# Kernel tuning notes

Hardware: AMD Instinct MI355X
Metric: run time of the kernel (lower is better)

Reference implementation:

```python
"""Hybrid streaming-encoder residual block (DEPTH layers, parallel head groups).

Each layer:
  h   = RMSNorm_pre(x)
  p   = h @ w_in  -> columns partitioned into
        [stick-breaking q | k | v | MLA q-latent | MLA kv-latent | MLA shared rotary key]
  o_A = stick-breaking attention (8 heads x 128, no positional encoding, strictly causal)
  o_B = multi-head latent attention (8 heads, low-rank q / kv latents, decoupled rotary key,
        block-causal chunk mask with CHUNK = 64)
  x   = x + RMSNorm_post( concat(RMSNorm(o_A), RMSNorm(o_B)) @ w_o )
  h   = RMSNorm_pre(x)
  u   = causal depthwise conv (width 3) over positions of h @ w_up
  x   = x + RMSNorm_post( (gelu(u_gate) * u_val) @ w_down )

Inputs:  x (BATCH, SEQ, D_MODEL) float32, positions (BATCH, SEQ) int32, per-layer weights
         stacked on a leading DEPTH axis.
Output:  (BATCH, SEQ, D_MODEL).
"""
import jax, jax.numpy as jnp
from jax import lax
import numpy as np

D_MODEL = 2048
BATCH = 4
SEQ = 2048
DEPTH = 1

CHUNK = 64
Q_BLOCK = 128
SB_HEADS = 8
SB_HEAD_DIM = 128
SB_WIDTH = SB_HEADS * SB_HEAD_DIM
MLA_HEADS = 8
MLA_NOPE_DIM = 128
MLA_ROPE_DIM = 64
MLA_V_DIM = 128
MLA_Q_RANK = 512
MLA_KV_RANK = 256
MLA_QK_DIM = MLA_NOPE_DIM + MLA_ROPE_DIM
MLA_WIDTH = MLA_HEADS * MLA_V_DIM
MIX_WIDTH = SB_WIDTH + MLA_WIDTH
IN_COLS = 3 * SB_WIDTH + MLA_Q_RANK + MLA_KV_RANK + MLA_ROPE_DIM
D_FF = 5632
CONV_WIDTH = 3
ROPE_THETA = 10000.0
EPS = 1e-6


def rmsnorm(x, g):
    xf = x.astype(jnp.float32)
    y = xf * lax.rsqrt(jnp.mean(xf * xf, axis=-1, keepdims=True) + EPS)
    return (y * g.astype(jnp.float32)).astype(x.dtype)


def rope_tables(positions):
    half = MLA_ROPE_DIM // 2
    inv_freq = ROPE_THETA ** (-jnp.arange(half, dtype=jnp.float32) / half)
    ang = positions.astype(jnp.float32)[..., None] * inv_freq
    return jnp.cos(ang), jnp.sin(ang)


def apply_rope(x, cos, sin):
    x1, x2 = jnp.split(x.astype(jnp.float32), 2, axis=-1)
    return jnp.concatenate([x1 * cos - x2 * sin, x1 * sin + x2 * cos], axis=-1).astype(x.dtype)


def stick_breaking_attention(q, k, v):
    """q,k,v (B,S,H,D). A[t,s] = sigmoid(z_ts) * prod_{s<j<t} (1 - sigmoid(z_tj)), s < t."""
    S, Dh = q.shape[1], q.shape[-1]
    scale = Dh ** -0.5
    outs = []
    for q0 in range(0, S, Q_BLOCK):
        q_end = q0 + Q_BLOCK
        z = jnp.einsum('bqhd,bkhd->bhqk', q[:, q0:q_end], k[:, :q_end]).astype(jnp.float32) * scale
        t = q0 + jnp.arange(Q_BLOCK)
        s = jnp.arange(q_end)
        mask = s[None, :] < t[:, None]
        log_1m = jnp.where(mask, -jax.nn.softplus(z), 0.0)
        after = lax.cumsum(log_1m, axis=3, reverse=True) - log_1m
        a = jnp.where(mask, jnp.exp(jax.nn.log_sigmoid(z) + after), 0.0)
        outs.append(jnp.einsum('bhqk,bkhd->bqhd', a.astype(v.dtype), v[:, :q_end]))
    return jnp.concatenate(outs, axis=1)


def mla_attention(q_nope, q_rope, k_nope, k_rope, v):
    """q_nope,k_nope (B,S,H,128), q_rope (B,S,H,64), k_rope (B,S,64) shared over heads, v (B,S,H,128)."""
    S = q_nope.shape[1]
    scale = MLA_QK_DIM ** -0.5
    outs = []
    for q0 in range(0, S, Q_BLOCK):
        q_end = q0 + Q_BLOCK
        s_nope = jnp.einsum('bqhd,bkhd->bhqk', q_nope[:, q0:q_end], k_nope[:, :q_end])
        s_rope = jnp.einsum('bqhd,bkd->bhqk', q_rope[:, q0:q_end], k_rope[:, :q_end])
        scores = (s_nope.astype(jnp.float32) + s_rope.astype(jnp.float32)) * scale
        t_chunk = (q0 + jnp.arange(Q_BLOCK)) // CHUNK
        s_chunk = jnp.arange(q_end) // CHUNK
        mask = s_chunk[None, :] <= t_chunk[:, None]
        p = jax.nn.softmax(jnp.where(mask, scores, -jnp.inf), axis=-1)
        outs.append(jnp.einsum('bhqk,bkhd->bqhd', p.astype(v.dtype), v[:, :q_end]))
    return jnp.concatenate(outs, axis=1)


def causal_depthwise_conv(u, w, b):
    S = u.shape[1]
    up = jnp.pad(u, ((0, 0), (CONV_WIDTH - 1, 0), (0, 0)))
    y = up[:, 0:S] * w[0]
    for j in range(1, CONV_WIDTH):
        y = y + up[:, j:j + S] * w[j]
    return y + b


def setup_inputs(seed: int = 0) -> dict:
    key = jax.random.key(seed)
    ks = jax.random.split(key, 20)
    f32 = jnp.float32
    L = DEPTH

    def wt(k, shape, fan_in):
        return jax.random.normal(k, shape, f32) * fan_in ** -0.5

    def gain(k, shape):
        return 1.0 + 0.02 * jax.random.normal(k, shape, f32)

    x = jax.random.normal(ks[0], (BATCH, SEQ, D_MODEL), f32)
    positions = jnp.tile(jnp.arange(SEQ, dtype=jnp.int32)[None, :], (BATCH, 1))
    return {
        "x": x,
        "positions": positions,
        "g_attn_pre": gain(ks[1], (L, D_MODEL)),
        "w_in": wt(ks[2], (L, D_MODEL, IN_COLS), D_MODEL),
        "g_cq": gain(ks[3], (L, MLA_Q_RANK)),
        "w_uq": wt(ks[4], (L, MLA_Q_RANK, MLA_HEADS * MLA_QK_DIM), MLA_Q_RANK),
        "g_ckv": gain(ks[5], (L, MLA_KV_RANK)),
        "w_ukv": wt(ks[6], (L, MLA_KV_RANK, MLA_HEADS * (MLA_NOPE_DIM + MLA_V_DIM)), MLA_KV_RANK),
        "g_out_sb": gain(ks[7], (L, SB_WIDTH)),
        "g_out_mla": gain(ks[8], (L, MLA_WIDTH)),
        "w_o": wt(ks[9], (L, MIX_WIDTH, D_MODEL), MIX_WIDTH),
        "g_attn_post": gain(ks[10], (L, D_MODEL)),
        "g_ffn_pre": gain(ks[11], (L, D_MODEL)),
        "w_up": wt(ks[12], (L, D_MODEL, 2 * D_FF), D_MODEL),
        "conv_w": wt(ks[13], (L, CONV_WIDTH, 2 * D_FF), CONV_WIDTH),
        "conv_b": 0.02 * jax.random.normal(ks[14], (L, 2 * D_FF), f32),
        "w_down": wt(ks[15], (L, D_FF, D_MODEL), D_FF),
        "g_ffn_post": gain(ks[16], (L, D_MODEL)),
    }


def reference(x, positions, g_attn_pre, w_in, g_cq, w_uq, g_ckv, w_ukv, g_out_sb, g_out_mla,
              w_o, g_attn_post, g_ffn_pre, w_up, conv_w, conv_b, w_down, g_ffn_post):
    B, S, _ = x.shape
    cos, sin = rope_tables(positions)
    split_points = np.cumsum([SB_WIDTH, SB_WIDTH, SB_WIDTH, MLA_Q_RANK, MLA_KV_RANK])
    split_points = split_points.tolist()
    for l in range(DEPTH):
        h = rmsnorm(x, g_attn_pre[l])
        proj = h @ w_in[l]
        q_sb, k_sb, v_sb, c_q, c_kv, k_rope = jnp.split(proj, split_points, axis=-1)

        o_sb = stick_breaking_attention(
            q_sb.reshape(B, S, SB_HEADS, SB_HEAD_DIM),
            k_sb.reshape(B, S, SB_HEADS, SB_HEAD_DIM),
            v_sb.reshape(B, S, SB_HEADS, SB_HEAD_DIM)).reshape(B, S, SB_WIDTH)

        q = (rmsnorm(c_q, g_cq[l]) @ w_uq[l]).reshape(B, S, MLA_HEADS, MLA_QK_DIM)
        q_nope, q_rope = jnp.split(q, [MLA_NOPE_DIM], axis=-1)
        q_rope = apply_rope(q_rope, cos[:, :, None, :], sin[:, :, None, :])
        kv = (rmsnorm(c_kv, g_ckv[l]) @ w_ukv[l]).reshape(B, S, MLA_HEADS, MLA_NOPE_DIM + MLA_V_DIM)
        k_nope, v_mla = jnp.split(kv, [MLA_NOPE_DIM], axis=-1)
        k_rope = apply_rope(k_rope, cos, sin)
        o_mla = mla_attention(q_nope, q_rope, k_nope, k_rope, v_mla).reshape(B, S, MLA_WIDTH)

        mixed = jnp.concatenate([rmsnorm(o_sb, g_out_sb[l]), rmsnorm(o_mla, g_out_mla[l])], axis=-1)
        x = x + rmsnorm(mixed @ w_o[l], g_attn_post[l])

        h = rmsnorm(x, g_ffn_pre[l])
        u = causal_depthwise_conv(h @ w_up[l], conv_w[l], conv_b[l])
        gate, val = jnp.split(u, 2, axis=-1)
        y = (jax.nn.gelu(gate, approximate=True) * val) @ w_down[l]
        x = x + rmsnorm(y, g_ffn_post[l])
    return x
```

## Files before the change

### kernel.hip

```cpp
#include <hip/hip_runtime.h>
#include <hip/hip_bf16.h>
#include <hip/hip_cooperative_groups.h>
#include <cstdio>
#include <cstdint>
namespace cg = cooperative_groups;

typedef unsigned short bf16_t;
using bf16x8 = __attribute__((ext_vector_type(8))) short;
using s16x4  = __attribute__((ext_vector_type(4))) short;
using f32x4  = __attribute__((ext_vector_type(4))) float;
using f32x16 = __attribute__((ext_vector_type(16))) float;
using u32x4  = __attribute__((ext_vector_type(4))) unsigned;
using u32x2  = __attribute__((ext_vector_type(2))) unsigned;
using i32x4  = __attribute__((ext_vector_type(4))) int;
#define DEV __device__ __forceinline__
#define LDS_AS __attribute__((address_space(3)))
#define SBAR() __builtin_amdgcn_sched_barrier(0)

constexpr int T_ = 8192, DM = 2048, SEQ = 2048;
constexpr int INC = 3904, INP = 4096, DFF = 5632, DFF2 = 11264;
constexpr float EPS = 1e-6f;
#ifndef PHASES
#define PHASES 0x3ff
#endif
#define PH(k) if constexpr ((PHASES >> (k)) & 1)
constexpr size_t MiB = 1024 * 1024;
constexpr size_t OFF_WIN = 0, OFF_WUQ = 16 * MiB, OFF_WUKV = OFF_WUQ + 3 * MiB / 2, OFF_WO = OFF_WUKV + MiB, OFF_H = OFF_WO + 8 * MiB,
                 OFF_Y = OFF_H + 32 * MiB, OFF_ACT = 0, OFF_WUP = OFF_Y + 32 * MiB, OFF_WDN = OFF_WUP + 44 * MiB, OFF_UP = OFF_WDN + 22 * MiB,
                 OFF_PROJ = OFF_UP, OFF_Q = OFF_UP + 64 * MiB, OFF_KV = OFF_Q + 24 * MiB, OFF_O = OFF_KV + 32 * MiB, OFF_Y2 = OFF_UP,
                 OFF_COS = OFF_UP + 176 * MiB, OFF_SIN = OFF_COS + MiB, OFF_STC = OFF_SIN + MiB, OFF_STO = OFF_STC + MiB / 2,
                 OFF_STY = OFF_STO + MiB / 2, OFF_STY2 = OFF_STY + MiB, OFF_CNT = OFF_STY2 + MiB, WS_END = OFF_CNT + 256;

struct Params {
  const float* x; const int* pos; const float* g_attn_pre; const float* w_in; const float* g_cq; const float* w_uq; const float* g_ckv; const float* w_ukv;
  const float* g_out_sb; const float* g_out_mla; const float* w_o; const float* g_attn_post; const float* g_ffn_pre; const float* w_up; const float* conv_w;
  const float* conv_b; const float* w_down; const float* g_ffn_post; float* out; char* ws;
};

DEV unsigned cvtpk(float lo, float hi) { unsigned r; asm volatile("v_cvt_pk_bf16_f32 %0, %1, %2" : "=v"(r) : "v"(lo), "v"(hi)); return r; }
DEV float bf_lo(unsigned w) { return __uint_as_float(w << 16); }
DEV float bf_hi(unsigned w) { return __uint_as_float(w & 0xffff0000u); }
DEV int crow(int r, int hi) { return (r & 3) + 8 * (r >> 2) + 4 * hi; }
DEV int opaque_tid() { int t = threadIdx.x; asm volatile("" : "+v"(t)); return t; }
DEV float wave_sum(float s) {
  s += __shfl_xor(s, 32); s += __shfl_xor(s, 16); s += __shfl_xor(s, 8); s += __shfl_xor(s, 4); s += __shfl_xor(s, 2); s += __shfl_xor(s, 1); return s;
}

DEV const char* uptr(const void* p) {
  const unsigned long long v = (unsigned long long)p;
  const unsigned lo = __builtin_amdgcn_readfirstlane((unsigned)v), hi = __builtin_amdgcn_readfirstlane((unsigned)(v >> 32));
  return (const char*)(((unsigned long long)hi << 32) | lo);
}
DEV int lds_byte2(int r, int c) { int st = (r >> 4) * 2 + (c >> 5), ob = (r & 15) * 64 + (c & 31) * 2; return st * 1024 + (ob ^ (((ob >> 9) & 1) << 5)); }
DEV void stage_rc2(int b, int& R, int& C) { int st = b >> 10, sb = b & 1023, swz = sb ^ (((sb >> 9) & 1) << 5); R = (st >> 1) * 16 + swz / 64; C = (st & 1) * 32 + (swz % 64) / 2; }

template <int MODE> struct Epi {
  bf16_t* out; int ldo; const float* st_in; float* st_out; const float* cosT; const float* sinT;
  DEV void hook(f32x4 (&acc)[8][4], int rbase, int fr) const {
#pragma unroll
    for (int m = 0; m < 8; ++m) {
      const int row = rbase + m * 16 + fr; const float* sp = st_in + (size_t)row * 16;
      const f32x4 a0 = *(const f32x4*)(sp), a1 = *(const f32x4*)(sp + 4), b0 = *(const f32x4*)(sp + 8), b1 = *(const f32x4*)(sp + 12);
      const float ssb = (a0[0] + a0[1]) + (a0[2] + a0[3]) + (a1[0] + a1[1]) + (a1[2] + a1[3]);
      const float sml = (b0[0] + b0[1]) + (b0[2] + b0[3]) + (b1[0] + b1[1]) + (b1[2] + b1[3]);
      const float ratio = rsqrtf(ssb * (1.f / 1024.f) + EPS) / rsqrtf(sml * (1.f / 1024.f) + EPS);
#pragma unroll
      for (int n = 0; n < 4; ++n) acc[m][n] *= ratio;
      asm volatile("" ::: "memory");
    }
  }
  DEV void operator()(const f32x4 (&acc)[8][4], int rbase, int cbase, int fr, int fq) const {
    const bool do_rope = MODE == 0 ? (cbase == 3840) : (MODE == 1 ? ((cbase % 192) == 128) : false);
    const bool do_stat = MODE == 0 ? (cbase >= 3072 && cbase < 3840) : (MODE == 3 || MODE == 5);
    const int slot = MODE == 0 ? ((cbase - 3072) >> 6) : (cbase >> 6);
    constexpr int SS = MODE == 0 ? 16 : 32;
#pragma unroll
    for (int m = 0; m < 8; ++m) {
      const int row = rbase + m * 16 + fr;
      float rs = 1.f;
      if (MODE == 1) { const float* sp = st_in + (size_t)row * 16; const f32x4 a0 = *(const f32x4*)(sp), a1 = *(const f32x4*)(sp + 4);
        rs = rsqrtf(((a0[0] + a0[1]) + (a0[2] + a0[3]) + (a1[0] + a1[1]) + (a1[2] + a1[3])) * (1.f / 512.f) + EPS); }
      if (MODE == 2) { const f32x4 a0 = *(const f32x4*)(st_in + (size_t)row * 16 + 8); rs = rsqrtf(((a0[0] + a0[1]) + (a0[2] + a0[3])) * (1.f / 256.f) + EPS); }
      if (MODE == 3) { const float* sp = st_in + (size_t)row * 16 + 8; const f32x4 a0 = *(const f32x4*)(sp), a1 = *(const f32x4*)(sp + 4);
        rs = rsqrtf(((a0[0] + a0[1]) + (a0[2] + a0[3]) + (a1[0] + a1[1]) + (a1[2] + a1[3])) * (1.f / 1024.f) + EPS); }
      f32x4 v[4];
#pragma unroll
      for (int n = 0; n < 4; ++n) v[n] = acc[m][n] * rs;
      if (MODE <= 1) {
        if (do_rope) {
          const f32x4 c0 = *(const f32x4*)(cosT + (size_t)row * 32 + fq * 4), c1 = *(const f32x4*)(cosT + (size_t)row * 32 + 16 + fq * 4);
          const f32x4 s0 = *(const f32x4*)(sinT + (size_t)row * 32 + fq * 4), s1 = *(const f32x4*)(sinT + (size_t)row * 32 + 16 + fq * 4);
          const f32x4 x1a = v[0], x2a = v[2], x1b = v[1], x2b = v[3];
          v[0] = x1a * c0 - x2a * s0; v[2] = x1a * s0 + x2a * c0; v[1] = x1b * c1 - x2b * s1; v[3] = x1b * s1 + x2b * c1;
        }
      }
      if (MODE == 0 || MODE == 3 || MODE == 5) {
        if (do_stat) {
          float s = 0.f;
#pragma unroll
          for (int n = 0; n < 4; ++n) s += (v[n][0] * v[n][0] + v[n][1] * v[n][1]) + (v[n][2] * v[n][2] + v[n][3] * v[n][3]);
          s += __shfl_xor(s, 16); s += __shfl_xor(s, 32);
          *(float*)((char*)uptr(st_out) + (unsigned)(row * SS + slot) * 4u) = s;
        }
      }
      char* ob = (char*)uptr(out); const unsigned oo = (unsigned)(row * ldo + cbase + fq * 4) * 2u;
#pragma unroll
      for (int n = 0; n < 4; ++n) { u32x2 w; w[0] = cvtpk(v[n][0], v[n][1]); w[1] = cvtpk(v[n][2], v[n][3]); *(u32x2*)(ob + oo + n * 32) = w; }
      asm volatile("" ::: "memory");
    }
  }
};

template <int MODE>
DEV void gemm_phase(char* shm, const bf16_t* __restrict__ A, int lda, const bf16_t* __restrict__ Bt, int K, int nN, const Epi<MODE>& epi) {
  constexpr int TILE_B = 32768, STAGE_B = 65536;
  const int tid = opaque_tid(), wid = tid >> 6, lane = tid & 63, wr = wid >> 2, wc = wid & 3, fr = lane & 15, fq = lane >> 4;
  unsigned oA[4], oB[4];
#pragma unroll
  for (int i = 0; i < 4; ++i) { int R, C; stage_rc2(wid * 1024 + i * 8192 + lane * 16, R, C); oA[i] = (unsigned)(R * lda + C) * 2u; oB[i] = (unsigned)(R * K + C) * 2u; }
  const int nt = K >> 6, nUnits = 32 * nN;
  LDS_AS char* lshm = (LDS_AS char*)shm;
#define G_SA(b) (shm + (b) * STAGE_B)
#define G_SB(b) (shm + (b) * STAGE_B + TILE_B)
#define G_STAGE(buf, kt) do { const char* a_ = uptr(Ab + (kt) * 64); const char* b_ = uptr(Bb + (kt) * 64); _Pragma("unroll") for (int i = 0; i < 4; ++i) { \
      __builtin_amdgcn_global_load_lds((const unsigned*)(a_ + oA[i]), (LDS_AS unsigned*)(lshm + (buf) * STAGE_B + wid * 1024 + i * 8192), 16, 0, 0); \
      __builtin_amdgcn_global_load_lds((const unsigned*)(b_ + oB[i]), (LDS_AS unsigned*)(lshm + (buf) * STAGE_B + TILE_B + wid * 1024 + i * 8192), 16, 0, 0); } } while (0)
#define G_KSTEP(buf, ks) do { bf16x8 At[8], Bf[4]; \
      _Pragma("unroll") for (int m = 0; m < 8; ++m) At[m] = *(const bf16x8*)(G_SA(buf) + lds_byte2(wr * 128 + m * 16 + fr, (ks) * 32 + fq * 8)); \
      _Pragma("unroll") for (int n = 0; n < 4; ++n) Bf[n] = *(const bf16x8*)(G_SB(buf) + lds_byte2(wc * 64 + n * 16 + fr, (ks) * 32 + fq * 8)); \
      _Pragma("unroll") for (int m = 0; m < 8; ++m) _Pragma("unroll") for (int n = 0; n < 4; ++n) \
        acc[m][n] = __builtin_amdgcn_mfma_f32_16x16x32_bf16(Bf[n], At[m], acc[m][n], 0, 0, 0); SBAR(); } while (0)
  for (int u = blockIdx.x; u < nUnits; u += gridDim.x) {
    const int pm = (u & 15) + 16 * (u / (16 * nN)), pn = (u >> 4) % nN;
    const bf16_t* Ab = A + (size_t)pm * 256 * lda; const bf16_t* Bb = Bt + (size_t)pn * 256 * K;
    f32x4 acc[8][4];
#pragma unroll
    for (int m = 0; m < 8; ++m)
#pragma unroll
      for (int n = 0; n < 4; ++n) acc[m][n] = (f32x4){0.f, 0.f, 0.f, 0.f};
    G_STAGE(0, 0); asm volatile("s_waitcnt vmcnt(0)" ::: "memory"); __syncthreads();
    for (int t = 0; t < nt; ++t) {
      const int cur = t & 1;
      if (t + 1 < nt) G_STAGE(cur ^ 1, t + 1);
      if (MODE == 3) { if (t == 16) { const int t2 = opaque_tid(); epi.hook(acc, pm * 256 + ((t2 >> 8) & 1) * 128, t2 & 15); } }
      G_KSTEP(cur, 0); G_KSTEP(cur, 1);
      asm volatile("s_waitcnt vmcnt(0)" ::: "memory"); __syncthreads();
    }
    { const int t2 = opaque_tid(); epi(acc, pm * 256 + ((t2 >> 8) & 1) * 128, pn * 256 + ((t2 >> 6) & 3) * 64, t2 & 15, (t2 >> 4) & 3); }
  }
#undef G_SA
#undef G_SB
#undef G_STAGE
#undef G_KSTEP
}

DEV int v_st(int k, int c) { const int kk = (k & ~0xC) | ((k & 4) << 1) | ((k & 8) >> 1); return ((kk >> 3) * 4 + (c >> 5)) * 512 + ((kk & 7) * 32 + (c & 31)) * 2; }
DEV int v_rd_base(int lane) { return ((lane & 3) << 3) | (((lane >> 2) & 3) << 6) | (((lane >> 4) & 1) << 5) | (((lane >> 5) & 1) << 8); }
constexpr int v_rd_off(int d0, int ks, int half) { return d0 * 512 + ks * 4096 + half * 2048; }
template <int OFF> DEV s16x4 tr_read(int vb) { s16x4 r; asm volatile("ds_read_b64_tr_b16 %0, %1 offset:%2" : "=&v"(r) : "v"(vb), "i"(OFF) : "memory"); return r; }
template <int D0> DEV void pv_one(f32x16& od, int vb, bf16x8 pa0, bf16x8 pa1, bf16x8 pa2, bf16x8 pa3) {
  const s16x4 l0 = tr_read<v_rd_off(D0, 0, 0)>(vb), h0 = tr_read<v_rd_off(D0, 0, 1)>(vb), l1 = tr_read<v_rd_off(D0, 1, 0)>(vb), h1 = tr_read<v_rd_off(D0, 1, 1)>(vb);
  const s16x4 l2 = tr_read<v_rd_off(D0, 2, 0)>(vb), h2 = tr_read<v_rd_off(D0, 2, 1)>(vb), l3 = tr_read<v_rd_off(D0, 3, 0)>(vb), h3 = tr_read<v_rd_off(D0, 3, 1)>(vb);
  asm volatile("s_waitcnt lgkmcnt(0)" ::: "memory"); SBAR();
// ... 58 lines not shown
  const int sr = tid >> 4, sc = (tid & 15) * 8, vst0 = v_st(sr, sc), vst1 = v_st(32 + sr, sc), krr = tid >> 3, krc = (tid & 7) * 8;
  const int vb0 = (int)(unsigned)(uintptr_t)(lds + SHMK) + v_rd_base(lane);
  bf16x8 ks0, ks1, vs0, vs1, kx;
#define A_LOAD(jt) do { const int kt0_ = (jt) * 64; \
    ks0 = *(const bf16x8*)(Kb + (size_t)(kt0_ + sr) * ldk + sc); ks1 = *(const bf16x8*)(Kb + (size_t)(kt0_ + 32 + sr) * ldk + sc); \
    vs0 = *(const bf16x8*)(Vb + (size_t)(kt0_ + sr) * ldv + sc); vs1 = *(const bf16x8*)(Vb + (size_t)(kt0_ + 32 + sr) * ldv + sc); \
    if (MLA) kx = *(const bf16x8*)(Krb + (size_t)(kt0_ + krr) * ldkr + krc); SBAR(); } while (0)
#define A_WRITE(b) do { char* base_ = lds + (b) * BUF; \
    *(bf16x8*)(base_ + KSWZ(sr, sc * 2)) = ks0; *(bf16x8*)(base_ + KSWZ(32 + sr, sc * 2)) = ks1; \
    *(bf16x8*)(base_ + SHMK + vst0) = vs0; *(bf16x8*)(base_ + SHMK + vst1) = vs1; \
    if (MLA) *(bf16x8*)(base_ + KSWZ(krr, (128 + krc) * 2)) = kx; } while (0)
  A_LOAD(NT - 1); A_WRITE(0); A_LOAD(NT - 2); __syncthreads();
  for (int i = 0; i < NT; ++i) {
    const int jt = NT - 1 - i, cur = i & 1;
    if (i + 1 < NT) A_WRITE(cur ^ 1);
    if (i + 2 < NT) A_LOAD(jt - 2);
    if (jt <= jmax) {
      const char* Kl = lds + cur * BUF;
      f32x16 p0, p1;
#pragma unroll
      for (int r = 0; r < 16; ++r) { p0[r] = 0.f; p1[r] = 0.f; }
#pragma unroll
      for (int d0 = 0; d0 < ND; ++d0) {
        const int cb = (d0 * 16 + hi * 8) * 2;
        const bf16x8 b0 = *(const bf16x8*)(Kl + KSWZ(r32, cb));
        const bf16x8 b1 = *(const bf16x8*)(Kl + KSWZ(32 + r32, cb));
        p0 = __builtin_amdgcn_mfma_f32_32x32x16_bf16(b0, qr[d0], p0, 0, 0, 0);
        p1 = __builtin_amdgcn_mfma_f32_32x32x16_bf16(b1, qr[d0], p1, 0, 0, 0);
      }
      if (MLA) {
        constexpr float C2 = 0.07216878364870323f * 1.4426950408889634f;
        float pmax = p0[0];
// ... 12 lines not shown
          ps = __uint_as_float(rr[0]) + __uint_as_float(rr[1]); }
        l_reg = l_reg * alpha + ps;
        if (__any(alpha < 1.f)) {
          if (hi == 0) al_l[r32] = alpha;
          asm volatile("s_waitcnt lgkmcnt(0)" ::: "memory");
#pragma unroll
          for (int r = 0; r < 16; ++r) { const float a = al_l[crow(r, hi)];
#pragma unroll
            for (int d = 0; d < 4; ++d) o[d][r] *= a; }
        }
      } else {
        sb_tile(p0, p1, carry, jt == jmax, jt * 64, qrow, hi);
      }
      bf16x8 pa0, pa1, pa2, pa3;
      PK4(p0, 0, pa0); PK4(p0, 8, pa1); PK4(p1, 0, pa2); PK4(p1, 8, pa3);
      const int vb = vb0 + cur * BUF;
      pv_one<0>(o[0], vb, pa0, pa1, pa2, pa3); pv_one<1>(o[1], vb, pa0, pa1, pa2, pa3); pv_one<2>(o[2], vb, pa0, pa1, pa2, pa3); pv_one<3>(o[3], vb, pa0, pa1, pa2, pa3);
    }
    __syncthreads();
  }
  if (MLA) {
    if (hi == 0) li_l[r32] = l_reg;
    asm volatile("s_waitcnt lgkmcnt(0)" ::: "memory");
#pragma unroll
    for (int r = 0; r < 16; ++r) { const float rl = 1.f / li_l[crow(r, hi)];
#pragma unroll
      for (int d = 0; d < 4; ++d) o[d][r] *= rl; }
  }
#pragma unroll
  for (int r = 0; r < 16; ++r) {
// ... 27 lines not shown
#pragma unroll
    for (int j = 0; j < 4; ++j) w[j] = cvtpk(tile[(kh + 8 * q + 2 * j) * 257 + n], tile[(kh + 8 * q + 2 * j + 1) * 257 + n]);
    *(u32x4*)(dst + (size_t)(n0 + n) * K + k0 + kh + 8 * q) = w;
  }
  __syncthreads();
}

DEV float gelu_tanh(float x) {
  const float u = x + 0.044715f * x * x * x;
  return x * __builtin_amdgcn_rcpf(1.f + __builtin_amdgcn_exp2f(-2.302208198f * u));
}

__global__ void __launch_bounds__(512, 2) fwd_kernel(Params p) {
  __shared__ __attribute__((aligned(1024))) char shm[131072];
  __shared__ int s_unit;
  cg::grid_group grid = cg::this_grid();
  const int bid = blockIdx.x, nblk = gridDim.x;
  char* ws = p.ws;
  bf16_t* WIN = (bf16_t*)(ws + OFF_WIN); bf16_t* WUQ = (bf16_t*)(ws + OFF_WUQ); bf16_t* WUKV = (bf16_t*)(ws + OFF_WUKV); bf16_t* WO = (bf16_t*)(ws + OFF_WO);
  bf16_t* H = (bf16_t*)(ws + OFF_H); bf16_t* Y = (bf16_t*)(ws + OFF_Y); bf16_t* ACT = (bf16_t*)(ws + OFF_ACT); bf16_t* WUP = (bf16_t*)(ws + OFF_WUP);
  bf16_t* WDN = (bf16_t*)(ws + OFF_WDN); bf16_t* UP = (bf16_t*)(ws + OFF_UP); bf16_t* PROJ = (bf16_t*)(ws + OFF_PROJ); bf16_t* Q = (bf16_t*)(ws + OFF_Q);
  bf16_t* KV = (bf16_t*)(ws + OFF_KV); bf16_t* O = (bf16_t*)(ws + OFF_O); bf16_t* Y2 = (bf16_t*)(ws + OFF_Y2);
  float* COS = (float*)(ws + OFF_COS); float* SIN = (float*)(ws + OFF_SIN); float* STC = (float*)(ws + OFF_STC); float* STO = (float*)(ws + OFF_STO);
  float* STY = (float*)(ws + OFF_STY); float* STY2 = (float*)(ws + OFF_STY2); unsigned* CNT = (unsigned*)(ws + OFF_CNT);

  PH(0) {
    const int tid = opaque_tid(), wid = tid >> 6, lane = tid & 63;
    if (bid == 0 && tid == 0) *CNT = 0u;
    for (int ti = bid; ti < 2960; ti += nblk) {
      const float* src; bf16_t* dst; const float* g = nullptr; int K, N, ntn, loc;
      if (ti < 512) { src = p.w_in; dst = WIN; K = 2048; N = INC; ntn = 16; loc = ti; }
      else if (ti < 560) { src = p.w_uq; dst = WUQ; g = p.g_cq; K = 512; N = 1536; ntn = 6; loc = ti - 512; }
      else if (ti < 592) { src = p.w_ukv; dst = WUKV; g = p.g_ckv; K = 256; N = 2048; ntn = 8; loc = ti - 560; }
      else if (ti < 848) { src = p.w_o; dst = WO; K = 2048; N = 2048; ntn = 8; loc = ti - 592; }
      else if (ti < 2256) { src = p.w_up; dst = WUP; K = 2048; N = DFF2; ntn = 44; loc = ti - 848; }
      else { src = p.w_down; dst = WDN; K = DFF; N = 2048; ntn = 8; loc = ti - 2256; }
      const int kt = loc / ntn, ntile = loc % ntn;
      if (ti >= 592 && ti < 848) g = (kt < 16) ? p.g_out_sb : (p.g_out_mla - 1024);
      transpose_tile(shm, src, dst, g, K, N, kt, ntile);
    }
    for (int i = 0; i < 4; ++i) {
      const int t = bid * 8 + wid + i * 2048;
      if (t < T_) {
// ... 3 lines not shown
        ss = wave_sum(ss); const float r = rsqrtf(ss * (1.f / 2048.f) + EPS);
#pragma unroll
        for (int j = 0; j < 8; ++j) { const f32x4 g4 = *(const f32x4*)(p.g_attn_pre + j * 256 + lane * 4); const f32x4 y = v[j] * r * g4;
          u32x2 w; w[0] = cvtpk(y[0], y[1]); w[1] = cvtpk(y[2], y[3]); *(u32x2*)(H + (size_t)t * DM + j * 256 + lane * 4) = w; }
      }
    }
    for (int idx = bid * 512 + tid; idx < T_ * 32; idx += nblk * 512) {
      const int t = idx >> 5, fi = idx & 31;
      const float inv = exp2f(-(float)fi * (13.287712379549449f / 32.f));
      const float ang = (float)p.pos[t] * inv;
      double rev = (double)ang * 0.15915494309189535; rev -= floor(rev);
      const float rf = (float)rev;
      COS[idx] = __builtin_amdgcn_cosf(rf); SIN[idx] = __builtin_amdgcn_sinf(rf);
    }
  }
  grid.sync();
  PH(1) { Epi<0> e; e.out = PROJ; e.ldo = INP; e.st_in = nullptr; e.st_out = STC; e.cosT = COS; e.sinT = SIN;
    gemm_phase<0>(shm, H, DM, WIN, 2048, 16, e); }
  grid.sync();
  PH(2) { Epi<1> e; e.out = Q; e.ldo = 1536; e.st_in = STC; e.st_out = nullptr; e.cosT = COS; e.sinT = SIN;
    gemm_phase<1>(shm, PROJ + 3072, INP, WUQ, 512, 6, e);
    Epi<2> e2; e2.out = KV; e2.ldo = 2048; e2.st_in = STC; e2.st_out = nullptr; e2.cosT = nullptr; e2.sinT = nullptr;
    gemm_phase<2>(shm, PROJ + 3584, INP, WUKV, 256, 8, e2); }
  grid.sync();
  PH(3) for (;;) {
    const int tid = opaque_tid();
    if (tid == 0) s_unit = (int)atomicAdd(CNT, 1u);
    __syncthreads();
    const int u = s_unit;
    __syncthreads();
    if (u >= 512) break;
    const int qb = 7 - (u >> 6), idx = u & 63, mla = idx >> 5, b = (idx & 31) >> 3, h = idx & 7;
    const size_t r0 = (size_t)b * SEQ;
    if (mla) attn_unit<true>(shm, Q + r0 * 1536 + h * 192, 1536, KV + r0 * 2048 + h * 256, 2048, PROJ + r0 * INP + 3840, INP, KV + r0 * 2048 + h * 256 + 128, 2048,
                             O + r0 * 2048 + 1024 + h * 128, 2048, STO + r0 * 16 + 8 + h, qb);
    else attn_unit<false>(shm, PROJ + r0 * INP + h * 128, INP, PROJ + r0 * INP + 1024 + h * 128, INP, nullptr, 0, PROJ + r0 * INP + 2048 + h * 128, INP,
                          O + r0 * 2048 + h * 128, 2048, STO + r0 * 16 + h, qb);
  }
  grid.sync();
  PH(4) { Epi<3> e; e.out = Y; e.ldo = 2048; e.st_in = STO; e.st_out = STY; e.cosT = nullptr; e.sinT = nullptr;
    gemm_phase<3>(shm, O, 2048, WO, 2048, 8, e); }
  grid.sync();
  PH(5) for (int i = 0; i < 4; ++i) {
    const int tid = opaque_tid(), wid = tid >> 6, lane = tid & 63;
    const int t = bid * 8 + wid + i * 2048;
    if (t < T_) {
      float s = STY[(size_t)t * 32 + (lane & 31)];
      s += __shfl_xor(s, 16); s += __shfl_xor(s, 8); s += __shfl_xor(s, 4); s += __shfl_xor(s, 2); s += __shfl_xor(s, 1);
      const float r = rsqrtf(s * (1.f / 2048.f) + EPS);
      f32x4 x1[4][2]; float ss = 0.f;
#pragma unroll
      for (int j = 0; j < 4; ++j) {
        const int c = j * 512 + lane * 8;
        const u32x4 yw = *(const u32x4*)(Y + (size_t)t * DM + c);
        const f32x4 xa = *(const f32x4*)(p.x + (size_t)t * DM + c), xb = *(const f32x4*)(p.x + (size_t)t * DM + c + 4);
        const f32x4 ga = *(const f32x4*)(p.g_attn_post + c), gb = *(const f32x4*)(p.g_attn_post + c + 4);
        const f32x4 ya = {bf_lo(yw[0]), bf_hi(yw[0]), bf_lo(yw[1]), bf_hi(yw[1])}, yb = {bf_lo(yw[2]), bf_hi(yw[2]), bf_lo(yw[3]), bf_hi(yw[3])};
// ... 1 lines not shown
        *(f32x4*)(p.out + (size_t)t * DM + c) = x1[j][0]; *(f32x4*)(p.out + (size_t)t * DM + c + 4) = x1[j][1];
#pragma unroll
        for (int q = 0; q < 2; ++q) ss += (x1[j][q][0] * x1[j][q][0] + x1[j][q][1] * x1[j][q][1]) + (x1[j][q][2] * x1[j][q][2] + x1[j][q][3] * x1[j][q][3]);
      }
      ss = wave_sum(ss); const float r2 = rsqrtf(ss * (1.f / 2048.f) + EPS);
#pragma unroll
      for (int j = 0; j < 4; ++j) {
        const int c = j * 512 + lane * 8;
        const f32x4 ga = *(const f32x4*)(p.g_ffn_pre + c), gb = *(const f32x4*)(p.g_ffn_pre + c + 4);
        const f32x4 ha = x1[j][0] * r2 * ga, hb = x1[j][1] * r2 * gb;
        u32x4 w; w[0] = cvtpk(ha[0], ha[1]); w[1] = cvtpk(ha[2], ha[3]); w[2] = cvtpk(hb[0], hb[1]); w[3] = cvtpk(hb[2], hb[3]);
        *(u32x4*)(H + (size_t)t * DM + c) = w;
      }
    }
  }
  grid.sync();
  PH(6) { Epi<4> e; e.out = UP; e.ldo = DFF2; e.st_in = nullptr; e.st_out = nullptr; e.cosT = nullptr; e.sinT = nullptr;
    gemm_phase<4>(shm, H, DM, WUP, 2048, 44, e); }
  grid.sync();
  PH(7) for (int task = bid * 512 + opaque_tid(); task < 512 * 704; task += nblk * 512) {
    const int chunk = task / 704, oct = task - chunk * 704, c = oct * 8, t0 = chunk * 16;
    f32x4 wg[3][2], wv[3][2], bg[2], bv[2];
#pragma unroll
    for (int j = 0; j < 3; ++j)
#pragma unroll
      for (int q = 0; q < 2; ++q) { wg[j][q] = *(const f32x4*)(p.conv_w + (size_t)j * DFF2 + c + q * 4); wv[j][q] = *(const f32x4*)(p.conv_w + (size_t)j * DFF2 + DFF + c + q * 4); }
#pragma unroll
    for (int q = 0; q < 2; ++q) { bg[q] = *(const f32x4*)(p.conv_b + c + q * 4); bv[q] = *(const f32x4*)(p.conv_b + DFF + c + q * 4); }
    u32x4 g2 = {0u, 0u, 0u, 0u}, g1 = g2, v2 = g2, v1 = g2;
    if ((t0 & (SEQ - 1)) != 0) {
      g2 = *(const u32x4*)(UP + (size_t)(t0 - 2) * DFF2 + c); g1 = *(const u32x4*)(UP + (size_t)(t0 - 1) * DFF2 + c);
      v2 = *(const u32x4*)(UP + (size_t)(t0 - 2) * DFF2 + DFF + c); v1 = *(const u32x4*)(UP + (size_t)(t0 - 1) * DFF2 + DFF + c);
    }
#pragma unroll 4
// ... 1 lines not shown
      const u32x4 g0 = *(const u32x4*)(UP + (size_t)(t0 + r) * DFF2 + c), v0 = *(const u32x4*)(UP + (size_t)(t0 + r) * DFF2 + DFF + c);
      u32x4 w;
#pragma unroll
      for (int q = 0; q < 4; ++q) {
        const int hq = q >> 1, e0 = (q & 1) * 2;
        const float ug0 = wg[0][hq][e0] * bf_lo(g2[q]) + wg[1][hq][e0] * bf_lo(g1[q]) + wg[2][hq][e0] * bf_lo(g0[q]) + bg[hq][e0];
        const float ug1 = wg[0][hq][e0 + 1] * bf_hi(g2[q]) + wg[1][hq][e0 + 1] * bf_hi(g1[q]) + wg[2][hq][e0 + 1] * bf_hi(g0[q]) + bg[hq][e0 + 1];
        const float uv0 = wv[0][hq][e0] * bf_lo(v2[q]) + wv[1][hq][e0] * bf_lo(v1[q]) + wv[2][hq][e0] * bf_lo(v0[q]) + bv[hq][e0];
        const float uv1 = wv[0][hq][e0 + 1] * bf_hi(v2[q]) + wv[1][hq][e0 + 1] * bf_hi(v1[q]) + wv[2][hq][e0 + 1] * bf_hi(v0[q]) + bv[hq][e0 + 1];
        w[q] = cvtpk(gelu_tanh(ug0) * uv0, gelu_tanh(ug1) * uv1);
      }
      *(u32x4*)(ACT + (size_t)(t0 + r) * DFF + c) = w;
      g2 = g1; g1 = g0; v2 = v1; v1 = v0;
    }
  }
  grid.sync();
  PH(8) { Epi<5> e; e.out = Y2; e.ldo = 2048; e.st_in = nullptr; e.st_out = STY2; e.cosT = nullptr; e.sinT = nullptr;
    gemm_phase<5>(shm, ACT, DFF, WDN, DFF, 8, e); }
  grid.sync();
  PH(9) for (int i = 0; i < 4; ++i) {
    const int tid = opaque_tid(), wid = tid >> 6, lane = tid & 63;
    const int t = bid * 8 + wid + i * 2048;
    if (t < T_) {
      float s = STY2[(size_t)t * 32 + (lane & 31)];
      s += __shfl_xor(s, 16); s += __shfl_xor(s, 8); s += __shfl_xor(s, 4); s += __shfl_xor(s, 2); s += __shfl_xor(s, 1);
      const float r = rsqrtf(s * (1.f / 2048.f) + EPS);
#pragma unroll
      for (int j = 0; j < 4; ++j) {
        const int c = j * 512 + lane * 8;
        const u32x4 yw = *(const u32x4*)(Y2 + (size_t)t * DM + c);
        const f32x4 xa = *(const f32x4*)(p.out + (size_t)t * DM + c), xb = *(const f32x4*)(p.out + (size_t)t * DM + c + 4);
        const f32x4 ga = *(const f32x4*)(p.g_ffn_post + c), gb = *(const f32x4*)(p.g_ffn_post + c + 4);
        const f32x4 ya = {bf_lo(yw[0]), bf_hi(yw[0]), bf_lo(yw[1]), bf_hi(yw[1])}, yb = {bf_lo(yw[2]), bf_hi(yw[2]), bf_lo(yw[3]), bf_hi(yw[3])};
        *(f32x4*)(p.out + (size_t)t * DM + c) = xa + ya * r * ga; *(f32x4*)(p.out + (size_t)t * DM + c + 4) = xb + yb * r * gb;
// ... 6 lines not shown
  if (n_in != 18 || ws_size < WS_END) { fprintf(stderr, "kernel_launch: unexpected n_in %d / ws_size %zu (need %zu)\n", n_in, ws_size, (size_t)WS_END); return; }
  static int grid_blocks = 0;
  if (!grid_blocks) {
    int dev = 0, cus = 0, per_cu = 0;
    (void)hipGetDevice(&dev);
    (void)hipDeviceGetAttribute(&cus, hipDeviceAttributeMultiprocessorCount, dev);
    (void)hipOccupancyMaxActiveBlocksPerMultiprocessor(&per_cu, fwd_kernel, 512, 0);
    if (per_cu < 1) per_cu = 1;
    grid_blocks = cus;
  }
  Params p{};
  p.x = (const float*)d_in[0]; p.pos = (const int*)d_in[1]; p.g_attn_pre = (const float*)d_in[2]; p.w_in = (const float*)d_in[3]; p.g_cq = (const float*)d_in[4];
  p.w_uq = (const float*)d_in[5]; p.g_ckv = (const float*)d_in[6]; p.w_ukv = (const float*)d_in[7]; p.g_out_sb = (const float*)d_in[8]; p.g_out_mla = (const float*)d_in[9];
  p.w_o = (const float*)d_in[10]; p.g_attn_post = (const float*)d_in[11]; p.g_ffn_pre = (const float*)d_in[12]; p.w_up = (const float*)d_in[13]; p.conv_w = (const float*)d_in[14];
  p.conv_b = (const float*)d_in[15]; p.w_down = (const float*)d_in[16]; p.g_ffn_post = (const float*)d_in[17]; p.out = (float*)d_out; p.ws = (char*)d_ws;
  void* args[] = {&p};
  hipError_t e = hipLaunchCooperativeKernel((void*)fwd_kernel, dim3(grid_blocks), dim3(512), args, 0, stream);
  if (e != hipSuccess) fprintf(stderr, "cooperative launch failed: %s (grid %d)\n", hipGetErrorString(e), grid_blocks);
}
```

Baseline: 1.780 ms.

## Replace grid.sync with hierarchical XCD-aware barrier and trim GEMM/attention overheads

Swaps every cooperative-groups grid sync for a custom two-level barrier that first gathers blocks per XCD and then across XCDs, with a spin timeout. The counters are zeroed by a memset before each launch. It also precomputes the per-row norm scales for the output-projection GEMM into shared memory once per tile instead of reloading them per fragment. LDS fragment addresses are hoisted into fixed base offsets, and stores use explicit global address-space pointers. In the attention loop the next K/V load is moved after the QK compute. The aim is lower barrier latency and less redundant address and stat work, at the cost of a hand-rolled barrier whose correctness depends on the atomics and the timeout fallback, plus an extra memset launch.

```diff
diff --git a/kernel.hip b/kernel.hip
--- a/kernel.hip
+++ b/kernel.hip
@@ -15,6 +15,7 @@
 using i32x4  = __attribute__((ext_vector_type(4))) int;
 #define DEV __device__ __forceinline__
 #define LDS_AS __attribute__((address_space(3)))
+#define GLB_AS __attribute__((address_space(1)))
 #define SBAR() __builtin_amdgcn_sched_barrier(0)
 
 constexpr int T_ = 8192, DM = 2048, SEQ = 2048;
@@ -23,13 +24,17 @@
 #ifndef PHASES
 #define PHASES 0x3ff
 #endif
-#define PH(k) if constexpr ((PHASES >> (k)) & 1)
+#ifndef REPMASK
+#define REPMASK 0
+#endif
+#define EXTRA_SYNC 0
+#define PH(k) if constexpr ((PHASES >> (k)) & 1) for (int rep_ = 0; rep_ < 1 + ((REPMASK >> (k)) & 1); ++rep_)
 constexpr size_t MiB = 1024 * 1024;
 constexpr size_t OFF_WIN = 0, OFF_WUQ = 16 * MiB, OFF_WUKV = OFF_WUQ + 3 * MiB / 2, OFF_WO = OFF_WUKV + MiB, OFF_H = OFF_WO + 8 * MiB,
                  OFF_Y = OFF_H + 32 * MiB, OFF_ACT = 0, OFF_WUP = OFF_Y + 32 * MiB, OFF_WDN = OFF_WUP + 44 * MiB, OFF_UP = OFF_WDN + 22 * MiB,
                  OFF_PROJ = OFF_UP, OFF_Q = OFF_UP + 64 * MiB, OFF_KV = OFF_Q + 24 * MiB, OFF_O = OFF_KV + 32 * MiB, OFF_Y2 = OFF_UP,
                  OFF_COS = OFF_UP + 176 * MiB, OFF_SIN = OFF_COS + MiB, OFF_STC = OFF_SIN + MiB, OFF_STO = OFF_STC + MiB / 2,
-                 OFF_STY = OFF_STO + MiB / 2, OFF_STY2 = OFF_STY + MiB, OFF_CNT = OFF_STY2 + MiB, WS_END = OFF_CNT + 256;
+                 OFF_STY = OFF_STO + MiB / 2, OFF_STY2 = OFF_STY + MiB, OFF_CNT = OFF_STY2 + MiB, WS_END = OFF_CNT + 16384;
 
 struct Params {
   const float* x; const int* pos; const float* g_attn_pre; const float* w_in; const float* g_cq; const float* w_uq; const float* g_ckv; const float* w_ukv;
@@ -51,25 +56,92 @@
   const unsigned lo = __builtin_amdgcn_readfirstlane((unsigned)v), hi = __builtin_amdgcn_readfirstlane((unsigned)(v >> 32));
   return (const char*)(((unsigned long long)hi << 32) | lo);
 }
+
+#define XB_TMO      128
+#define XB_XCNT(j)  (256  + 64 * (j))
+#define XB_XSUB(j)  (1280 + 64 * (j))
+#define XB_XGEN(j)  (2304 + 64 * (j))
+#define XB_TOP      3328
+#define XB_TOPGEN   3392
+#define XB_QCNT     3456
+#define XCD_BAR_WORDS 3520
+#define XB_SPIN_CAP (1u << 18)
+DEV unsigned xb_ld(unsigned* p)              { return __hip_atomic_load(p, __ATOMIC_RELAXED, __HIP_MEMORY_SCOPE_AGENT); }
+DEV unsigned xb_add(unsigned* p, unsigned v) { return __hip_atomic_fetch_add(p, v, __ATOMIC_RELAXED, __HIP_MEMORY_SCOPE_AGENT); }
+DEV unsigned xb_xcc_id() { return (unsigned)__builtin_amdgcn_s_getreg((3 << 11) | 20) & 0xFu; }
+#define XB_SPIN(cond, bar) do { unsigned _sp = 0; while (cond) { __builtin_amdgcn_s_sleep(1); \
+    if ((++_sp & 255u) == 0u) { if (xb_ld(&(bar)[XB_TMO])) break; if (_sp > XB_SPIN_CAP) { atomicAdd(&(bar)[XB_TMO], 1u); break; } } } } while (0)
+struct XcdBarrier { unsigned* bar; unsigned x; volatile LDS_AS unsigned* st; };
+DEV XcdBarrier xcd_barrier_post(unsigned* bar, volatile LDS_AS unsigned* st) {
+  XcdBarrier b; b.bar = bar; b.x = xb_xcc_id(); b.st = st;
+  if (threadIdx.x == 0) (void)xb_add(&bar[XB_XCNT(b.x)], 1u);
+  return b;
+}
+DEV void xcd_barrier_complete(unsigned* bar, unsigned x, unsigned& nloc, unsigned& nx) {
+  const unsigned G = gridDim.x * gridDim.y * gridDim.z;
+  unsigned sum, cnt, mine, sp = 0u;
+  for (;;) {
+    sum = 0u; cnt = 0u; mine = 0u;
+#pragma unroll
+    for (unsigned j = 0; j < 16; ++j) { const unsigned c = xb_ld(&bar[XB_XCNT(j)]); sum += c; cnt += (c > 0u) ? 1u : 0u; mine = (j == x) ? c : mine; }
+    if (sum == G) break;
+    __builtin_amdgcn_s_sleep(1);
+    if ((++sp & 255u) == 0u) { if (xb_ld(&bar[XB_TMO])) break; if (sp > XB_SPIN_CAP) { atomicAdd(&bar[XB_TMO], 1u); break; } }
+  }
+  nloc = mine > 0u ? mine : 1u; nx = cnt > 0u ? cnt : 1u;
+}
+DEV void xcd_barrier(const XcdBarrier& b) {
+  asm volatile("s_waitcnt vmcnt(0)" ::: "memory");
+  __syncthreads();
+  if (threadIdx.x == 0) {
+    unsigned* bar = b.bar;
+    __builtin_amdgcn_s_waitcnt(0);
+    unsigned nloc = b.st[0], nx = b.st[1];
+    if (nloc == 0u) { xcd_barrier_complete(bar, b.x, nloc, nx); b.st[0] = nloc; b.st[1] = nx; }
+    const unsigned old = xb_add(&bar[XB_XSUB(b.x)], 1u);
+    const unsigned gen = old / nloc;
+    if (old + 1u == (gen + 1u) * nloc) {
+      __builtin_amdgcn_fence(__ATOMIC_RELEASE, "agent");
+      asm volatile("s_waitcnt vmcnt(0)" ::: "memory");
+      const unsigned og = xb_add(&bar[XB_TOP], 1u);
+      const unsigned tg = og / nx;
+      if (og + 1u == (tg + 1u) * nx) xb_add(&bar[XB_TOPGEN], 1u);
+      else XB_SPIN(xb_ld(&bar[XB_TOPGEN]) == tg, bar);
+      __builtin_amdgcn_fence(__ATOMIC_ACQUIRE, "agent");
+      xb_add(&bar[XB_XGEN(b.x)], 1u);
+      asm volatile("s_waitcnt vmcnt(0)" ::: "memory");
+    } else {
+      XB_SPIN(xb_ld(&bar[XB_XGEN(b.x)]) == gen, bar);
+      __builtin_amdgcn_fence(__ATOMIC_ACQUIRE, "agent");
+      asm volatile("s_waitcnt vmcnt(0)" ::: "memory");
+    }
+  }
+  __syncthreads();
+}
 DEV int lds_byte2(int r, int c) { int st = (r >> 4) * 2 + (c >> 5), ob = (r & 15) * 64 + (c & 31) * 2; return st * 1024 + (ob ^ (((ob >> 9) & 1) << 5)); }
 DEV void stage_rc2(int b, int& R, int& C) { int st = b >> 10, sb = b & 1023, swz = sb ^ (((sb >> 9) & 1) << 5); R = (st >> 1) * 16 + swz / 64; C = (st & 1) * 32 + (swz % 64) / 2; }
 
 template <int MODE> struct Epi {
   bf16_t* out; int ldo; const float* st_in; float* st_out; const float* cosT; const float* sinT;
-  DEV void hook(f32x4 (&acc)[8][4], int rbase, int fr) const {
-#pragma unroll
-    for (int m = 0; m < 8; ++m) {
-      const int row = rbase + m * 16 + fr; const float* sp = st_in + (size_t)row * 16;
+  DEV void prep(float* rsc, int row0, int tid) const {
+    if (tid < 256) {
+      const float* sp = st_in + (size_t)(row0 + tid) * 16;
       const f32x4 a0 = *(const f32x4*)(sp), a1 = *(const f32x4*)(sp + 4), b0 = *(const f32x4*)(sp + 8), b1 = *(const f32x4*)(sp + 12);
       const float ssb = (a0[0] + a0[1]) + (a0[2] + a0[3]) + (a1[0] + a1[1]) + (a1[2] + a1[3]);
       const float sml = (b0[0] + b0[1]) + (b0[2] + b0[3]) + (b1[0] + b1[1]) + (b1[2] + b1[3]);
-      const float ratio = rsqrtf(ssb * (1.f / 1024.f) + EPS) / rsqrtf(sml * (1.f / 1024.f) + EPS);
+      const float rsb = rsqrtf(ssb * (1.f / 1024.f) + EPS), rml = rsqrtf(sml * (1.f / 1024.f) + EPS);
+      rsc[tid] = rsb / rml; rsc[256 + tid] = rml;
+    }
+  }
+  DEV void hook(f32x4 (&acc)[8][4], const float* rsc, int rloc, int fr) const {
+#pragma unroll
+    for (int m = 0; m < 8; ++m) {
+      const float ratio = rsc[rloc + m * 16 + fr];
 #pragma unroll
       for (int n = 0; n < 4; ++n) acc[m][n] *= ratio;
-      asm volatile("" ::: "memory");
-    }
-  }
-  DEV void operator()(const f32x4 (&acc)[8][4], int rbase, int cbase, int fr, int fq) const {
+    }
+  }
+  DEV void operator()(const f32x4 (&acc)[8][4], int rbase, int cbase, int fr, int fq, const float* rsc) const {
     const bool do_rope = MODE == 0 ? (cbase == 3840) : (MODE == 1 ? ((cbase % 192) == 128) : false);
     const bool do_stat = MODE == 0 ? (cbase >= 3072 && cbase < 3840) : (MODE == 3 || MODE == 5);
     const int slot = MODE == 0 ? ((cbase - 3072) >> 6) : (cbase >> 6);
@@ -81,8 +153,7 @@
       if (MODE == 1) { const float* sp = st_in + (size_t)row * 16; const f32x4 a0 = *(const f32x4*)(sp), a1 = *(const f32x4*)(sp + 4);
         rs = rsqrtf(((a0[0] + a0[1]) + (a0[2] + a0[3]) + (a1[0] + a1[1]) + (a1[2] + a1[3])) * (1.f / 512.f) + EPS); }
       if (MODE == 2) { const f32x4 a0 = *(const f32x4*)(st_in + (size_t)row * 16 + 8); rs = rsqrtf(((a0[0] + a0[1]) + (a0[2] + a0[3])) * (1.f / 256.f) + EPS); }
-      if (MODE == 3) { const float* sp = st_in + (size_t)row * 16 + 8; const f32x4 a0 = *(const f32x4*)(sp), a1 = *(const f32x4*)(sp + 4);
-        rs = rsqrtf(((a0[0] + a0[1]) + (a0[2] + a0[3]) + (a1[0] + a1[1]) + (a1[2] + a1[3])) * (1.f / 1024.f) + EPS); }
+      if (MODE == 3) rs = rsc[256 + (row & 255)];
       f32x4 v[4];
 #pragma unroll
       for (int n = 0; n < 4; ++n) v[n] = acc[m][n] * rs;
@@ -100,19 +171,19 @@
 #pragma unroll
           for (int n = 0; n < 4; ++n) s += (v[n][0] * v[n][0] + v[n][1] * v[n][1]) + (v[n][2] * v[n][2] + v[n][3] * v[n][3]);
           s += __shfl_xor(s, 16); s += __shfl_xor(s, 32);
-          *(float*)((char*)uptr(st_out) + (unsigned)(row * SS + slot) * 4u) = s;
+          *(GLB_AS float*)((GLB_AS char*)uptr(st_out) + (unsigned)(row * SS + slot) * 4u) = s;
         }
       }
-      char* ob = (char*)uptr(out); const unsigned oo = (unsigned)(row * ldo + cbase + fq * 4) * 2u;
-#pragma unroll
-      for (int n = 0; n < 4; ++n) { u32x2 w; w[0] = cvtpk(v[n][0], v[n][1]); w[1] = cvtpk(v[n][2], v[n][3]); *(u32x2*)(ob + oo + n * 32) = w; }
+      GLB_AS char* ob = (GLB_AS char*)uptr(out); const unsigned oo = (unsigned)(row * ldo + cbase + fq * 4) * 2u;
+#pragma unroll
+      for (int n = 0; n < 4; ++n) { u32x2 w; w[0] = cvtpk(v[n][0], v[n][1]); w[1] = cvtpk(v[n][2], v[n][3]); *(GLB_AS u32x2*)(ob + oo + n * 32) = w; }
       asm volatile("" ::: "memory");
     }
   }
 };
 
 template <int MODE>
-DEV void gemm_phase(char* shm, const bf16_t* __restrict__ A, int lda, const bf16_t* __restrict__ Bt, int K, int nN, const Epi<MODE>& epi) {
+DEV void gemm_phase(char* shm, float* rowsc, const bf16_t* __restrict__ A, int lda, const bf16_t* __restrict__ Bt, int K, int nN, const Epi<MODE>& epi) {
   constexpr int TILE_B = 32768, STAGE_B = 65536;
   const int tid = opaque_tid(), wid = tid >> 6, lane = tid & 63, wr = wid >> 2, wc = wid & 3, fr = lane & 15, fq = lane >> 4;
   unsigned oA[4], oB[4];
@@ -126,12 +197,16 @@
       __builtin_amdgcn_global_load_lds((const unsigned*)(a_ + oA[i]), (LDS_AS unsigned*)(lshm + (buf) * STAGE_B + wid * 1024 + i * 8192), 16, 0, 0); \
       __builtin_amdgcn_global_load_lds((const unsigned*)(b_ + oB[i]), (LDS_AS unsigned*)(lshm + (buf) * STAGE_B + TILE_B + wid * 1024 + i * 8192), 16, 0, 0); } } while (0)
 #define G_KSTEP(buf, ks) do { bf16x8 At[8], Bf[4]; \
-      _Pragma("unroll") for (int m = 0; m < 8; ++m) At[m] = *(const bf16x8*)(G_SA(buf) + lds_byte2(wr * 128 + m * 16 + fr, (ks) * 32 + fq * 8)); \
-      _Pragma("unroll") for (int n = 0; n < 4; ++n) Bf[n] = *(const bf16x8*)(G_SB(buf) + lds_byte2(wc * 64 + n * 16 + fr, (ks) * 32 + fq * 8)); \
+      _Pragma("unroll") for (int m = 0; m < 8; ++m) At[m] = *(const LDS_AS bf16x8*)(lshm + (buf) * STAGE_B + aoff + m * 2048 + (ks) * 1024); \
+      _Pragma("unroll") for (int n = 0; n < 4; ++n) Bf[n] = *(const LDS_AS bf16x8*)(lshm + (buf) * STAGE_B + TILE_B + boff + n * 2048 + (ks) * 1024); \
       _Pragma("unroll") for (int m = 0; m < 8; ++m) _Pragma("unroll") for (int n = 0; n < 4; ++n) \
         acc[m][n] = __builtin_amdgcn_mfma_f32_16x16x32_bf16(Bf[n], At[m], acc[m][n], 0, 0, 0); SBAR(); } while (0)
-  for (int u = blockIdx.x; u < nUnits; u += gridDim.x) {
+  const int aoff = lds_byte2(wr * 128 + fr, fq * 8), boff = lds_byte2(wc * 64 + fr, fq * 8);
+  int ui = 0;
+  for (int u = blockIdx.x; u < nUnits; u += gridDim.x, ++ui) {
     const int pm = (u & 15) + 16 * (u / (16 * nN)), pn = (u >> 4) % nN;
+    float* rsc = rowsc + (ui & 1) * 512;
+    if (MODE == 3) epi.prep(rsc, pm * 256, tid);
     const bf16_t* Ab = A + (size_t)pm * 256 * lda; const bf16_t* Bb = Bt + (size_t)pn * 256 * K;
     f32x4 acc[8][4];
 #pragma unroll
@@ -142,11 +217,11 @@
     for (int t = 0; t < nt; ++t) {
       const int cur = t & 1;
       if (t + 1 < nt) G_STAGE(cur ^ 1, t + 1);
-      if (MODE == 3) { if (t == 16) { const int t2 = opaque_tid(); epi.hook(acc, pm * 256 + ((t2 >> 8) & 1) * 128, t2 & 15); } }
+      if (MODE == 3) { if (t == 16) { const int t2 = opaque_tid(); epi.hook(acc, rsc, ((t2 >> 8) & 1) * 128, t2 & 15); } }
       G_KSTEP(cur, 0); G_KSTEP(cur, 1);
       asm volatile("s_waitcnt vmcnt(0)" ::: "memory"); __syncthreads();
     }
-    { const int t2 = opaque_tid(); epi(acc, pm * 256 + ((t2 >> 8) & 1) * 128, pn * 256 + ((t2 >> 6) & 3) * 64, t2 & 15, (t2 >> 4) & 3); }
+    { const int t2 = opaque_tid(); epi(acc, pm * 256 + ((t2 >> 8) & 1) * 128, pn * 256 + ((t2 >> 6) & 3) * 64, t2 & 15, (t2 >> 4) & 3, rsc); }
   }
 #undef G_SA
 #undef G_SB
@@ -235,8 +310,8 @@
   for (int i = 0; i < NT; ++i) {
     const int jt = NT - 1 - i, cur = i & 1;
     if (i + 1 < NT) A_WRITE(cur ^ 1);
-    if (i + 2 < NT) A_LOAD(jt - 2);
-    if (jt <= jmax) {
+    if (jt > jmax) { if (i + 2 < NT) A_LOAD(jt - 2); }
+    else {
       const char* Kl = lds + cur * BUF;
       f32x16 p0, p1;
 #pragma unroll
@@ -279,6 +354,7 @@
       }
       bf16x8 pa0, pa1, pa2, pa3;
       PK4(p0, 0, pa0); PK4(p0, 8, pa1); PK4(p1, 0, pa2); PK4(p1, 8, pa3);
+      if (i + 2 < NT) A_LOAD(jt - 2);
       const int vb = vb0 + cur * BUF;
       pv_one<0>(o[0], vb, pa0, pa1, pa2, pa3); pv_one<1>(o[1], vb, pa0, pa1, pa2, pa3); pv_one<2>(o[2], vb, pa0, pa1, pa2, pa3); pv_one<3>(o[3], vb, pa0, pa1, pa2, pa3);
     }
@@ -336,7 +412,14 @@
 __global__ void __launch_bounds__(512, 2) fwd_kernel(Params p) {
   __shared__ __attribute__((aligned(1024))) char shm[131072];
   __shared__ int s_unit;
+  __shared__ float rowsc[1024];
+  __shared__ uint4 xb_words;
   cg::grid_group grid = cg::this_grid();
+  if (threadIdx.x == 0) xb_words = make_uint4(0u, 0u, 0u, 0u);
+  __syncthreads();
+  unsigned* BAR = (unsigned*)(p.ws + OFF_CNT);
+  const XcdBarrier xb = xcd_barrier_post(BAR, (volatile LDS_AS unsigned*)&xb_words);
+  if (p.ws == nullptr) grid.sync();
   const int bid = blockIdx.x, nblk = gridDim.x;
   char* ws = p.ws;
   bf16_t* WIN = (bf16_t*)(ws + OFF_WIN); bf16_t* WUQ = (bf16_t*)(ws + OFF_WUQ); bf16_t* WUKV = (bf16_t*)(ws + OFF_WUKV); bf16_t* WO = (bf16_t*)(ws + OFF_WO);
@@ -344,11 +427,10 @@
   bf16_t* WDN = (bf16_t*)(ws + OFF_WDN); bf16_t* UP = (bf16_t*)(ws + OFF_UP); bf16_t* PROJ = (bf16_t*)(ws + OFF_PROJ); bf16_t* Q = (bf16_t*)(ws + OFF_Q);
   bf16_t* KV = (bf16_t*)(ws + OFF_KV); bf16_t* O = (bf16_t*)(ws + OFF_O); bf16_t* Y2 = (bf16_t*)(ws + OFF_Y2);
   float* COS = (float*)(ws + OFF_COS); float* SIN = (float*)(ws + OFF_SIN); float* STC = (float*)(ws + OFF_STC); float* STO = (float*)(ws + OFF_STO);
-  float* STY = (float*)(ws + OFF_STY); float* STY2 = (float*)(ws + OFF_STY2); unsigned* CNT = (unsigned*)(ws + OFF_CNT);
+  float* STY = (float*)(ws + OFF_STY); float* STY2 = (float*)(ws + OFF_STY2); unsigned* CNT = BAR + XB_QCNT;
 
   PH(0) {
     const int tid = opaque_tid(), wid = tid >> 6, lane = tid & 63;
-    if (bid == 0 && tid == 0) *CNT = 0u;
     for (int ti = bid; ti < 2960; ti += nblk) {
       const float* src; bf16_t* dst; const float* g = nullptr; int K, N, ntn, loc;
       if (ti < 512) { src = p.w_in; dst = WIN; K = 2048; N = INC; ntn = 16; loc = ti; }
@@ -382,18 +464,19 @@
       COS[idx] = __builtin_amdgcn_cosf(rf); SIN[idx] = __builtin_amdgcn_sinf(rf);
     }
   }
-  grid.sync();
+  xcd_barrier(xb);
+  for (int es_ = 0; es_ < EXTRA_SYNC; ++es_) xcd_barrier(xb);
   PH(1) { Epi<0> e; e.out = PROJ; e.ldo = INP; e.st_in = nullptr; e.st_out = STC; e.cosT = COS; e.sinT = SIN;
-    gemm_phase<0>(shm, H, DM, WIN, 2048, 16, e); }
-  grid.sync();
+    gemm_phase<0>(shm, rowsc, H, DM, WIN, 2048, 16, e); }
+  xcd_barrier(xb);
   PH(2) { Epi<1> e; e.out = Q; e.ldo = 1536; e.st_in = STC; e.st_out = nullptr; e.cosT = COS; e.sinT = SIN;
-    gemm_phase<1>(shm, PROJ + 3072, INP, WUQ, 512, 6, e);
+    gemm_phase<1>(shm, rowsc, PROJ + 3072, INP, WUQ, 512, 6, e);
     Epi<2> e2; e2.out = KV; e2.ldo = 2048; e2.st_in = STC; e2.st_out = nullptr; e2.cosT = nullptr; e2.sinT = nullptr;
-    gemm_phase<2>(shm, PROJ + 3584, INP, WUKV, 256, 8, e2); }
-  grid.sync();
+    gemm_phase<2>(shm, rowsc, PROJ + 3584, INP, WUKV, 256, 8, e2); }
+  xcd_barrier(xb);
   PH(3) for (;;) {
     const int tid = opaque_tid();
-    if (tid == 0) s_unit = (int)atomicAdd(CNT, 1u);
+    if (tid == 0) s_unit = (int)atomicAdd(CNT + rep_, 1u);
     __syncthreads();
     const int u = s_unit;
     __syncthreads();
@@ -405,10 +488,10 @@
     else attn_unit<false>(shm, PROJ + r0 * INP + h * 128, INP, PROJ + r0 * INP + 1024 + h * 128, INP, nullptr, 0, PROJ + r0 * INP + 2048 + h * 128, INP,
                           O + r0 * 2048 + h * 128, 2048, STO + r0 * 16 + h, qb);
   }
-  grid.sync();
+  xcd_barrier(xb);
   PH(4) { Epi<3> e; e.out = Y; e.ldo = 2048; e.st_in = STO; e.st_out = STY; e.cosT = nullptr; e.sinT = nullptr;
-    gemm_phase<3>(shm, O, 2048, WO, 2048, 8, e); }
-  grid.sync();
+    gemm_phase<3>(shm, rowsc, O, 2048, WO, 2048, 8, e); }
+  xcd_barrier(xb);
   PH(5) for (int i = 0; i < 4; ++i) {
     const int tid = opaque_tid(), wid = tid >> 6, lane = tid & 63;
     const int t = bid * 8 + wid + i * 2048;
@@ -440,10 +523,10 @@
       }
     }
   }
-  grid.sync();
+  xcd_barrier(xb);
   PH(6) { Epi<4> e; e.out = UP; e.ldo = DFF2; e.st_in = nullptr; e.st_out = nullptr; e.cosT = nullptr; e.sinT = nullptr;
-    gemm_phase<4>(shm, H, DM, WUP, 2048, 44, e); }
-  grid.sync();
+    gemm_phase<4>(shm, rowsc, H, DM, WUP, 2048, 44, e); }
+  xcd_barrier(xb);
   PH(7) for (int task = bid * 512 + opaque_tid(); task < 512 * 704; task += nblk * 512) {
     const int chunk = task / 704, oct = task - chunk * 704, c = oct * 8, t0 = chunk * 16;
     f32x4 wg[3][2], wv[3][2], bg[2], bv[2];
@@ -475,10 +558,10 @@
       g2 = g1; g1 = g0; v2 = v1; v1 = v0;
     }
   }
-  grid.sync();
+  xcd_barrier(xb);
   PH(8) { Epi<5> e; e.out = Y2; e.ldo = 2048; e.st_in = nullptr; e.st_out = STY2; e.cosT = nullptr; e.sinT = nullptr;
-    gemm_phase<5>(shm, ACT, DFF, WDN, DFF, 8, e); }
-  grid.sync();
+    gemm_phase<5>(shm, rowsc, ACT, DFF, WDN, DFF, 8, e); }
+  xcd_barrier(xb);
   PH(9) for (int i = 0; i < 4; ++i) {
     const int tid = opaque_tid(), wid = tid >> 6, lane = tid & 63;
     const int t = bid * 8 + wid + i * 2048;
@@ -515,6 +598,7 @@
   p.w_uq = (const float*)d_in[5]; p.g_ckv = (const float*)d_in[6]; p.w_ukv = (const float*)d_in[7]; p.g_out_sb = (const float*)d_in[8]; p.g_out_mla = (const float*)d_in[9];
   p.w_o = (const float*)d_in[10]; p.g_attn_post = (const float*)d_in[11]; p.g_ffn_pre = (const float*)d_in[12]; p.w_up = (const float*)d_in[13]; p.conv_w = (const float*)d_in[14];
   p.conv_b = (const float*)d_in[15]; p.w_down = (const float*)d_in[16]; p.g_ffn_post = (const float*)d_in[17]; p.out = (float*)d_out; p.ws = (char*)d_ws;
+  (void)hipMemsetAsync((char*)d_ws + OFF_CNT, 0, 16384, stream);
   void* args[] = {&p};
   hipError_t e = hipLaunchCooperativeKernel((void*)fwd_kernel, dim3(grid_blocks), dim3(512), args, 0, stream);
   if (e != hipSuccess) fprintf(stderr, "cooperative launch failed: %s (grid %d)\n", hipGetErrorString(e), grid_blocks);
```

Result: faster. 1.585 ms (-11.0%).
